# Optimization experiments

Hardware: AMD Instinct MI355X
Metric: run time of the kernel (lower is better)

The kernel has to match this reference:

```python
import jax, jax.numpy as jnp
from jax import lax
import numpy as np

D_MODEL = 2048
BATCH = 4
SEQ = 2048
DEPTH = 2

HEAD_DIM = 128
N_MIX_HEADS = D_MODEL // HEAD_DIM
A_HEADS = N_MIX_HEADS // 4
B_HEADS = (N_MIX_HEADS - A_HEADS) // 2
C_HEADS = N_MIX_HEADS - A_HEADS - B_HEADS
C_KV_HEADS = 2
A_KEY_DIM = 128
A_CHUNK = 16
DILATED_PATTERNS = ((128, 1), (512, 4), (2048, 16))
C_WINDOW = 128
BLOCK = 128
ROPE_THETA = 500000.0
ROPE_DIM = HEAD_DIM // 4
D_FF = 5632
CONV_WIDTH = 3
LN_EPS = 1e-5
ALPHA = (2 * DEPTH) ** 0.25
BETA = (8 * DEPTH) ** -0.25

A_KEY_WIDTH = A_HEADS * A_KEY_DIM
A_WIDTH = A_HEADS * HEAD_DIM
B_WIDTH = B_HEADS * HEAD_DIM
C_WIDTH = C_HEADS * HEAD_DIM
C_KV_WIDTH = C_KV_HEADS * HEAD_DIM
MIX_WIDTH = A_WIDTH + B_WIDTH + C_WIDTH
PROJ_SIZES = (A_KEY_WIDTH, A_KEY_WIDTH, A_WIDTH, A_WIDTH,
              B_WIDTH, B_WIDTH, B_WIDTH,
              C_WIDTH, C_KV_WIDTH, C_KV_WIDTH)
VALUE_BLOCKS = (2, 6, 9)


def layer_norm(x, g, b):
    xf = x.astype(jnp.float32)
    mu = jnp.mean(xf, -1, keepdims=True)
    var = jnp.mean(jnp.square(xf - mu), -1, keepdims=True)
    return ((xf - mu) * lax.rsqrt(var + LN_EPS) * g.astype(jnp.float32) + b.astype(jnp.float32)).astype(x.dtype)


def rms_norm(x, g):
    xf = x.astype(jnp.float32)
    return xf * lax.rsqrt(jnp.mean(jnp.square(xf), -1, keepdims=True) + LN_EPS) * g.astype(jnp.float32)


def rope_tables(seq):
    inv = ROPE_THETA ** (-jnp.arange(0, ROPE_DIM, 2, dtype=jnp.float32) / ROPE_DIM)
    ang = jnp.arange(seq, dtype=jnp.float32)[:, None] * inv[None, :]
    return jnp.cos(ang), jnp.sin(ang)


def partial_rope(x, cos, sin):
    half = ROPE_DIM // 2
    xr = x[..., :ROPE_DIM].astype(jnp.float32)
    x1, x2 = xr[..., :half], xr[..., half:]
    rot = jnp.concatenate([x1 * cos - x2 * sin, x2 * cos + x1 * sin], -1)
    return jnp.concatenate([rot.astype(x.dtype), x[..., ROPE_DIM:]], -1)


def banded_attention(q, k, v, max_lag, sink=None):
    b, h, L, dh = q.shape
    nb = -(-L // BLOCK)
    pad = nb * BLOCK - L
    padw = ((0, 0), (0, 0), (0, pad), (0, 0))
    qb = jnp.pad(q, padw).reshape(b, h, nb, BLOCK, dh)
    kb = jnp.pad(k, padw).reshape(b, h, nb, BLOCK, dh)
    vb = jnp.pad(v, padw).reshape(b, h, nb, BLOCK, dh)
    shift = ((0, 0), (0, 0), (1, 0), (0, 0), (0, 0))
    kk = jnp.concatenate([jnp.pad(kb, shift)[:, :, :-1], kb], axis=3)
    vv = jnp.concatenate([jnp.pad(vb, shift)[:, :, :-1], vb], axis=3)
    s = jnp.einsum('bhnqd,bhnkd->bhnqk', qb, kk, preferred_element_type=jnp.float32) * (dh ** -0.5)
    r = jnp.arange(BLOCK)[:, None]
    c = jnp.arange(2 * BLOCK)[None, :]
    lag = BLOCK + r - c
    kpos = (jnp.arange(nb)[:, None, None] - 1) * BLOCK + c[None]
    valid = ((lag >= 0) & (lag <= max_lag))[None] & (kpos >= 0)
    s = jnp.where(valid, s, -jnp.inf)
    m = jnp.max(s, -1)
    if sink is not None:
        sk = sink.astype(jnp.float32)[None, :, None, None]
        m = jnp.maximum(m, sk)
    e = jnp.exp(s - m[..., None])
    denom = jnp.sum(e, -1)
    if sink is not None:
        denom = denom + jnp.exp(sk - m)
    out = jnp.einsum('bhnqk,bhnkd->bhnqd', e, vv.astype(jnp.float32)) / denom[..., None]
    lse = m + jnp.log(denom)
    out = out.reshape(b, h, nb * BLOCK, dh)[:, :, :L].astype(q.dtype)
    return out, lse.reshape(b, h, nb * BLOCK)[:, :, :L]


def dilated_attention(q, k, v):
    b, h, S, dh = q.shape
    outs, lses = [], []
    for window, dil in DILATED_PATTERNS:
        L = S // dil
        def split(t):
            return t.reshape(b, h, L, dil, dh).transpose(0, 1, 3, 2, 4).reshape(b, h * dil, L, dh)
        o, lse = banded_attention(split(q), split(k), split(v), window // dil)
        outs.append(o.reshape(b, h, dil, L, dh).transpose(0, 1, 3, 2, 4).reshape(b, h, S, dh))
        lses.append(lse.reshape(b, h, dil, L).transpose(0, 1, 3, 2).reshape(b, h, S))
    w = jax.nn.softmax(jnp.stack(lses, 0), axis=0)
    out = jnp.einsum('pbhs,pbhsd->bhsd', w, jnp.stack(outs, 0).astype(jnp.float32))
    return out.astype(q.dtype)


def hgrn2(q, f_logit, i, g, lb, norm_w):
    b, S, _ = q.shape
    n = S // A_CHUNK
    def chunks(t, dim):
        return t.astype(jnp.float32).reshape(b, n, A_CHUNK, A_HEADS, dim).transpose(0, 3, 1, 2, 4)
    qc = jax.nn.silu(chunks(q, A_KEY_DIM))
    fg = lb.astype(jnp.float32).reshape(A_HEADS, 1, 1, A_KEY_DIM) + \
        (1.0 - lb.astype(jnp.float32).reshape(A_HEADS, 1, 1, A_KEY_DIM)) * jax.nn.sigmoid(chunks(f_logit, A_KEY_DIM))
    kc = 1.0 - fg
    vc = chunks(i, HEAD_DIM)
    bcum = jnp.cumsum(jnp.log(fg), axis=3)
    causal = jnp.tril(jnp.ones((A_CHUNK, A_CHUNK), dtype=bool))
    diff = bcum[:, :, :, :, None, :] - bcum[:, :, :, None, :, :]
    decay = jnp.exp(jnp.where(causal[:, :, None], diff, -jnp.inf))
    att = jnp.einsum('bhnik,bhnjk,bhnijk->bhnij', qc, kc, decay)
    o_intra = jnp.einsum('bhnij,bhnjv->bhniv', att, vc)
    blast = bcum[:, :, :, -1:, :]
    upd = jnp.einsum('bhnck,bhncv->bhnkv', kc * jnp.exp(blast - bcum), vc)
    cdec = jnp.exp(blast[:, :, :, 0, :])
    def step(state, inp):
        dec, u = inp
        return dec[..., None] * state + u, state
    s0 = jnp.zeros((b, A_HEADS, A_KEY_DIM, HEAD_DIM), jnp.float32)
    _, s_prev = lax.scan(step, s0, (jnp.moveaxis(cdec, 2, 0), jnp.moveaxis(upd, 2, 0)))
    s_prev = jnp.moveaxis(s_prev, 0, 2)
    o_inter = jnp.einsum('bhnck,bhnkv->bhncv', qc * jnp.exp(bcum), s_prev)
    o = (o_intra + o_inter).transpose(0, 2, 3, 1, 4).reshape(b, S, A_HEADS, HEAD_DIM)
    o = rms_norm(o, norm_w).reshape(b, S, A_WIDTH)
    return (o * jax.nn.silu(g.astype(jnp.float32))).astype(q.dtype)


def mixer_sublayer(x, w_in, lb, a_norm_w, c_sink, w_out, cos, sin):
    b, S, _ = x.shape
    proj = x @ w_in
    idx = [int(t) for t in np.cumsum(PROJ_SIZES)[:-1]]
    qA, fA, iA, gA, qB, kB, vB, qC, kC, vC = jnp.split(proj, idx, axis=-1)
    def heads(t, nh):
        return t.reshape(b, S, nh, HEAD_DIM).transpose(0, 2, 1, 3)
    def merge(t):
        return t.transpose(0, 2, 1, 3).reshape(b, S, -1)
    oA = hgrn2(qA, fA, iA, gA, lb, a_norm_w)
    oB = dilated_attention(partial_rope(heads(qB, B_HEADS), cos, sin),
                           partial_rope(heads(kB, B_HEADS), cos, sin), heads(vB, B_HEADS))
    rep = C_HEADS // C_KV_HEADS
    kCh = jnp.repeat(partial_rope(heads(kC, C_KV_HEADS), cos, sin), rep, axis=1)
    vCh = jnp.repeat(heads(vC, C_KV_HEADS), rep, axis=1)
    oC, _ = banded_attention(partial_rope(heads(qC, C_HEADS), cos, sin), kCh, vCh, C_WINDOW - 1, c_sink)
    mixed = jnp.concatenate([oA, merge(oB), merge(oC)], axis=-1)
    return mixed @ w_out


def conv_ffn(x, w_gate, w_up, conv_w, conv_b, w_down):
    S = x.shape[1]
    g = x @ w_gate
    u = x @ w_up
    gp = jnp.pad(g, ((0, 0), (CONV_WIDTH - 1, 0), (0, 0)))
    gc = conv_b
    for j in range(CONV_WIDTH):
        gc = gc + conv_w[j] * gp[:, j:j + S]
    return (jax.nn.silu(gc) * u) @ w_down


def setup_inputs(seed: int = 0) -> dict:
    key = jax.random.key(seed)
    ks = jax.random.split(key, 24)
    f32 = jnp.float32
    x = jax.random.normal(ks[0], (BATCH, SEQ, D_MODEL), f32)
    blocks = []
    for j, size in enumerate(PROJ_SIZES):
        w = jax.random.normal(ks[1 + j], (DEPTH, D_MODEL, size), f32) * D_MODEL ** -0.5
        if j in VALUE_BLOCKS:
            w = w * BETA
        blocks.append(w)
    w_in = jnp.concatenate(blocks, axis=-1)
    lb_logits = jax.random.normal(ks[11], (DEPTH, A_KEY_WIDTH), f32)
    a_norm_w = 1.0 + 0.02 * jax.random.normal(ks[12], (DEPTH, HEAD_DIM), f32)
    c_sinks = jax.random.normal(ks[13], (DEPTH, C_HEADS), f32)
    w_out = jax.random.normal(ks[14], (DEPTH, MIX_WIDTH, D_MODEL), f32) * (MIX_WIDTH ** -0.5) * BETA
    ln1_g = 1.0 + 0.02 * jax.random.normal(ks[15], (DEPTH, D_MODEL), f32)
    ln1_b = 0.02 * jax.random.normal(ks[16], (DEPTH, D_MODEL), f32)
    w_gate = jax.random.normal(ks[17], (DEPTH, D_MODEL, D_FF), f32) * D_MODEL ** -0.5
    w_up = jax.random.normal(ks[18], (DEPTH, D_MODEL, D_FF), f32) * (D_MODEL ** -0.5) * BETA
    conv_w = jax.random.normal(ks[19], (DEPTH, CONV_WIDTH, D_FF), f32) * CONV_WIDTH ** -0.5
    conv_b = 0.02 * jax.random.normal(ks[20], (DEPTH, D_FF), f32)
    w_down = jax.random.normal(ks[21], (DEPTH, D_FF, D_MODEL), f32) * (D_FF ** -0.5) * BETA
    ln2_g = 1.0 + 0.02 * jax.random.normal(ks[22], (DEPTH, D_MODEL), f32)
    ln2_b = 0.02 * jax.random.normal(ks[23], (DEPTH, D_MODEL), f32)
    return {"x": x, "w_in": w_in, "lb_logits": lb_logits, "a_norm_w": a_norm_w, "c_sinks": c_sinks,
            "w_out": w_out, "ln1_g": ln1_g, "ln1_b": ln1_b, "w_gate": w_gate, "w_up": w_up,
            "conv_w": conv_w, "conv_b": conv_b, "w_down": w_down, "ln2_g": ln2_g, "ln2_b": ln2_b}


def reference(x, w_in, lb_logits, a_norm_w, c_sinks, w_out, ln1_g, ln1_b, w_gate, w_up,
              conv_w, conv_b, w_down, ln2_g, ln2_b):
    cos, sin = rope_tables(x.shape[1])
    lbs = jnp.cumsum(jax.nn.softmax(lb_logits.astype(jnp.float32), axis=0), axis=0)
    lbs = lbs - lbs[0]
    for l in range(DEPTH):
        y = mixer_sublayer(x, w_in[l], lbs[l], a_norm_w[l], c_sinks[l], w_out[l], cos, sin)
        x = layer_norm(ALPHA * x + y, ln1_g[l], ln1_b[l])
        y = conv_ffn(x, w_gate[l], w_up[l], conv_w[l], conv_b[l], w_down[l])
        x = layer_norm(ALPHA * x + y, ln2_g[l], ln2_b[l])
    return x
```

## Files before the change

### kernel.hip

```cpp
#include <hip/hip_runtime.h>
#include <hip/hip_cooperative_groups.h>
#include <cstdio>
#include <cstdint>
namespace cg = cooperative_groups;
namespace pg8 {
#define PG8_LAS __attribute__((address_space(3)))
typedef unsigned short bf16_t;
typedef short bf16x8 __attribute__((ext_vector_type(8)));
typedef float f32x4 __attribute__((ext_vector_type(4)));
typedef unsigned u32x4 __attribute__((ext_vector_type(4)));
constexpr int BM = 256, BK = 64, HALF = 128, HTB = HALF * BK * 2  , STAGE_BYTES = 8 * HTB, NXCD = 8, WGM = 8;

__host__ __device__ __forceinline__ int lds_byte(int r, int c) { const int st = (r >> 4) * 2 + (c >> 5), rr = r & 15, cc = c & 31, ob = rr * 64 + cc * 2; return st * 1024 + (ob ^ (((ob >> 9) & 1) << 5)); }
__host__ __device__ __forceinline__ void stage_rc(int b, int& R, int& C) { const int st = b / 1024, sb = b % 1024, swz = sb ^ (((sb >> 9) & 1) << 5); R = (st >> 1) * 16 + swz / 64; C = (st & 1) * 32 + (swz % 64) / 2; }
__host__ __device__ __forceinline__ int perm32(int rho) { const int n = rho >> 4, i = rho & 15; return 8 * (i >> 2) + 4 * n + (i & 3); }

struct Unit { int pm, pn; };

struct StaticOrder {
    int nM, nN, nwg, G, c;
    __host__ __device__ void init(int M, int N, int G_, int c_) { nM = M / BM; nN = N / BM; nwg = nM * nN; G = G_; c = c_; }
    __host__ __device__ bool next(int i, Unit& u) const {
        const long L = (long)i * G + c; if (L >= nwg) return false;
        int wgid = (int)L; { const int q = nwg / NXCD, r = nwg % NXCD, xcd = wgid % NXCD, off = wgid / NXCD; wgid = (xcd < r ? xcd * (q + 1) : r * (q + 1) + (xcd - r) * q) + off; }
// ... 340 lines not shown
        for (int j = 0; j < 4; ++j) { const int c = 16 * (wid + i) + 4 * g + j, lag = 128 + r - c; const bool valid = (wid + i < 16) && lag >= 0 && lag <= maxlag && (tk0 + c >= 0);
            const float s = valid ? S[i][j] * scale : -1e30f; S[i][j] = s; mx = fmaxf(mx, s); }
    mx = fmaxf(mx, __shfl_xor(mx, 16)); mx = fmaxf(mx, __shfl_xor(mx, 32));
    if (hasSink) mx = fmaxf(mx, sink);
    float sum = 0.f;
#pragma unroll
    for (int i = 0; i < 10; ++i)
#pragma unroll
        for (int j = 0; j < 4; ++j) { const float p = __expf(S[i][j] - mx); S[i][j] = p; sum += p; }
    sum += __shfl_xor(sum, 16); sum += __shfl_xor(sum, 32);
    if (hasSink) sum += __expf(sink - mx);
    bf16x8 Pf[5];
#pragma unroll
    for (int sl = 0; sl < 5; ++sl) { u32x4 w; w.x = pk2(S[2 * sl][0], S[2 * sl][1]); w.y = pk2(S[2 * sl][2], S[2 * sl][3]); w.z = pk2(S[2 * sl + 1][0], S[2 * sl + 1][1]); w.w = pk2(S[2 * sl + 1][2], S[2 * sl + 1][3]); Pf[sl] = __builtin_bit_cast(bf16x8, w); }
    const float inv = 1.f / sum;
#pragma unroll
    for (int dt = 0; dt < 8; ++dt) { f32x4 acc = {0.f, 0.f, 0.f, 0.f}; const int d = 16 * dt + l15;
#pragma unroll
        for (int sl = 0; sl < 5; ++sl) { const int k0 = (wid + 2 * sl) < 15 ? (wid + 2 * sl) : 15, k1 = (wid + 2 * sl + 1) < 15 ? (wid + 2 * sl + 1) : 15;
            const u32x2 lo = *(const LAS u32x2*)(Vs + d * VROW + (16 * k0 + 4 * g) * 2), hi = *(const LAS u32x2*)(Vs + d * VROW + (16 * k1 + 4 * g) * 2);
            u32x4 w; w.x = lo.x; w.y = lo.y; w.z = hi.x; w.w = hi.y;
            acc = __builtin_amdgcn_mfma_f32_16x16x32_bf16(__builtin_bit_cast(bf16x8, w), Pf[sl], acc, 0, 0, 0); }
        acc = acc * inv; u32x2 w; w.x = pk2(acc[0], acc[1]); w.y = pk2(acc[2], acc[3]);
        *(u32x2*)(out + qrow * ldo + ocol + 16 * dt + 4 * g) = w; }
    if (lsep && g == 0) lsep[qrow * 6] = mx + __logf(sum);
    __syncthreads();
}

constexpr int HG_QT = 0, HG_KH = 17408, HG_V = 34816, HG_KT = 52224, HG_EB = 68608, HG_BUF = 70656;
struct HgRegs { u32x4 q[2], k[2], v[2], t[2], e; };
__device__ __forceinline__ void hgrn_load(HgRegs& R, const bf16_t* QTg, const bf16_t* KHg, const bf16_t* KTg, const float* EBg, const bf16_t* proj, int b, int h, int r, int tid) {
    const size_t row0 = (size_t)b * SEQ + 64 * r; const size_t c0 = row0 >> 4;
#pragma unroll
    for (int i = 0; i < 2; ++i) { const int e = tid + 512 * i, row = e >> 4, ch = e & 15;
        R.q[i] = *(const u32x4*)(QTg + (row0 + row) * 512 + h * 128 + ch * 8);
        R.k[i] = *(const u32x4*)(KHg + (row0 + row) * 512 + h * 128 + ch * 8);
        R.v[i] = *(const u32x4*)(proj + (row0 + row) * INW + 1024 + h * 128 + ch * 8);
        const int chk = e >> 8, wi = e & 255;
        R.t[i] = *(const u32x4*)(KTg + ((c0 + chk) * 512 + h * 128) * 16 + wi * 8); }
    R.e = (u32x4){0u, 0u, 0u, 0u};
    if (tid < 128) { const int chk = tid >> 5, wi = tid & 31; R.e = *(const u32x4*)(EBg + (c0 + chk) * 512 + h * 128 + wi * 4); }
}
__device__ __forceinline__ void hgrn_store(const HgRegs& R, LAS unsigned char* base, int tid) {
#pragma unroll
    for (int i = 0; i < 2; ++i) { const int e = tid + 512 * i, row = e >> 4, ch = e & 15;
        *(LAS u32x4*)(base + HG_QT + row * 272 + ch * 16) = R.q[i];
        *(LAS u32x4*)(base + HG_KH + row * 272 + ch * 16) = R.k[i];
        *(LAS u32x4*)(base + HG_V + row * 272 + ch * 16) = R.v[i];
        *(LAS u32x4*)(base + HG_KT + e * 16) = R.t[i]; }
    if (tid < 128) *(LAS u32x4*)(base + HG_EB + tid * 16) = R.e;
}
__device__ __forceinline__ void hgrn_compute(LAS unsigned char* base, f32x4 (&S)[8], float* oA, int b, int h, int r, int wid, int lane) {
    const int l15 = lane & 15, g = lane >> 4;
#pragma unroll 1
    for (int ch = 0; ch < 4; ++ch) {
        bf16x8 Qf[4], Kf[4];
#pragma unroll
        for (int p = 0; p < 4; ++p) { const int off = ((16 * ch + l15) * 136 + 32 * p + 4 * g) * 2;
            const u32x2 a = *(const LAS u32x2*)(base + HG_QT + off), a2 = *(const LAS u32x2*)(base + HG_QT + off + 32);
            const u32x2 c = *(const LAS u32x2*)(base + HG_KH + off), c2 = *(const LAS u32x2*)(base + HG_KH + off + 32);
            u32x4 w; w.x = a.x; w.y = a.y; w.z = a2.x; w.w = a2.y; Qf[p] = __builtin_bit_cast(bf16x8, w);
            w.x = c.x; w.y = c.y; w.z = c2.x; w.w = c2.y; Kf[p] = __builtin_bit_cast(bf16x8, w); }
        f32x4 att = {0.f, 0.f, 0.f, 0.f};
#pragma unroll
        for (int p = 0; p < 4; ++p) att = __builtin_amdgcn_mfma_f32_16x16x32_bf16(Kf[p], Qf[p], att, 0, 0, 0);
#pragma unroll
        for (int j = 0; j < 4; ++j) att[j] = (4 * g + j <= l15) ? att[j] : 0.f;
        u32x2 aw; aw.x = pk2(att[0], att[1]); aw.y = pk2(att[2], att[3]);
        const bf16x4 attA = __builtin_bit_cast(bf16x4, aw);
        const LAS bf16_t* vp = (const LAS bf16_t*)(base + HG_V + (16 * ch + 4 * g) * 272 + (16 * wid + l15) * 2);
        u32x2 vw; vw.x = (unsigned)vp[0] | ((unsigned)vp[136] << 16); vw.y = (unsigned)vp[272] | ((unsigned)vp[408] << 16);
        const bf16x4 Vf = __builtin_bit_cast(bf16x4, vw);
        f32x4 o = {0.f, 0.f, 0.f, 0.f};
        o = __builtin_amdgcn_mfma_f32_16x16x16bf16_1k(attA, Vf, o, 0, 0, 0);
#pragma unroll
        for (int p = 0; p < 4; ++p) { u32x4 w; w.x = pk2(S[2 * p][0], S[2 * p][1]); w.y = pk2(S[2 * p][2], S[2 * p][3]); w.z = pk2(S[2 * p + 1][0], S[2 * p + 1][1]); w.w = pk2(S[2 * p + 1][2], S[2 * p + 1][3]);
            o = __builtin_amdgcn_mfma_f32_16x16x32_bf16(Qf[p], __builtin_bit_cast(bf16x8, w), o, 0, 0, 0); }
#pragma unroll
        for (int kt = 0; kt < 8; ++kt) { const f32x4 eb = *(const LAS f32x4*)(base + HG_EB + (ch * 128 + 16 * kt + 4 * g) * 4);
            const bf16x4 Kt = __builtin_bit_cast(bf16x4, *(const LAS u32x2*)(base + HG_KT + (ch * 128 + 16 * kt + l15) * 32 + 8 * g));
            S[kt] = __builtin_amdgcn_mfma_f32_16x16x16bf16_1k(Kt, Vf, S[kt] * eb, 0, 0, 0); }
        float* op = oA + (size_t)(b * SEQ + 64 * r + 16 * ch + 4 * g) * 512 + h * 128 + 16 * wid + l15;
#pragma unroll
        for (int j = 0; j < 4; ++j) op[(size_t)j * 512] = o[j];
    }
}
__device__ __forceinline__ void hgrn_block(LAS unsigned char* lds, const bf16_t* QTg, const bf16_t* KHg, const bf16_t* KTg, const float* EBg, const bf16_t* proj, float* oA, int b, int h, int tid, int wid, int lane) {
    f32x4 S[8];
#pragma unroll
    for (int i = 0; i < 8; ++i) S[i] = (f32x4){0.f, 0.f, 0.f, 0.f};
    HgRegs R;
    hgrn_load(R, QTg, KHg, KTg, EBg, proj, b, h, 0, tid);
    hgrn_store(R, lds, tid);
    __syncthreads();
#pragma unroll 1
    for (int r = 0; r < 32; ++r) {
        if (r + 1 < 32) hgrn_load(R, QTg, KHg, KTg, EBg, proj, b, h, r + 1, tid);
        hgrn_compute(lds + (r & 1) * HG_BUF, S, oA, b, h, r, wid, lane);
        if (r + 1 < 32) hgrn_store(R, lds + ((r + 1) & 1) * HG_BUF, tid);
        __syncthreads();
    }
}
__global__ void __launch_bounds__(NTHR, 2) fwd_megakernel(Ptrs P) {
    extern __shared__ __attribute__((aligned(16))) unsigned char lds_raw[];
    cg::grid_group grid = cg::this_grid();
    LAS unsigned char* lds = (LAS unsigned char*)lds_raw;
    int tid_ = threadIdx.x; asm volatile("" : "+v"(tid_));
    int tid = tid_, lane = tid & 63, wid = __builtin_amdgcn_readfirstlane(tid >> 6);
#define RETID() do { tid_ = threadIdx.x; asm volatile("" : "+v"(tid_)); tid = tid_; lane = tid & 63; wid = __builtin_amdgcn_readfirstlane(tid >> 6); } while (0)
    const int G = gridDim.x, bx = blockIdx.x;
    const int NGW = G * NWAVES;
#define gw (bx * NWAVES + wid)
    unsigned char* ws = P.ws;
    float* rope = (float*)(ws + WS_ROPE); float* lbs = (float*)(ws + WS_LBS);
    bf16_t* Win_t = (bf16_t*)(ws + WS_WIN); bf16_t* Wout_t = (bf16_t*)(ws + WS_WOUT); bf16_t* Wgu_t = (bf16_t*)(ws + WS_WGU); bf16_t* Wdn_t = (bf16_t*)(ws + WS_WDN);
    bf16_t* xb = (bf16_t*)(ws + WS_XB); float* xres = (float*)(ws + WS_XRES);
    bf16_t* proj = (bf16_t*)(ws + WS_PROJ); bf16_t* mixed = (bf16_t*)(ws + WS_MIXED); bf16_t* oBp = (bf16_t*)(ws + WS_OBP); float* oA = (float*)(ws + WS_OA); float* lseB = (float*)(ws + WS_LSE);
    bf16_t* gu = (bf16_t*)(ws + WS_GU);
    bf16_t* QTg = (bf16_t*)(ws + WS_QT); bf16_t* KHg = (bf16_t*)(ws + WS_KH); bf16_t* KTg = (bf16_t*)(ws + WS_KT); float* EBg = (float*)(ws + WS_EB);
    float* Z = P.out;

    convert_weights(P, 0, gw, NGW, lane);
    {
        const float* x = P.in[0];
        for (size_t i = (size_t)bx * NTHR + tid; i < (size_t)M_TOK * DM / 8; i += (size_t)G * NTHR) {
            const f32x4 a = *(const f32x4*)(x + i * 8), c = *(const f32x4*)(x + i * 8 + 4);
            u32x4 w; w.x = pk2(a[0], a[1]); w.y = pk2(a[2], a[3]); w.z = pk2(c[0], c[1]); w.w = pk2(c[2], c[3]);
            *(u32x4*)(xb + i * 8) = w; }
        const double CF[16] = {0.15915494309189535, 0.0700865215877985, 0.03086376340470123, 0.013591370636193905, 0.005985185712713705, 0.002635675898667414, 0.001160663641240061, 0.0005111175045375439,
                               0.00022507907903927653, 9.911730936901935e-05, 4.364795279280289e-05, 1.9221100684944863e-05, 8.464330808241401e-06, 3.727408601915352e-06, 1.6414262627950345e-06, 7.228293068832865e-07};
        for (int i = bx * NTHR + tid; i < SEQ * 16; i += G * NTHR) { const int pos = i >> 4, fi = i & 15;
            double cf = CF[0];
#pragma unroll
            for (int q = 1; q < 16; ++q) cf = (fi == q) ? CF[q] : cf;
            double rev = (double)pos * cf; rev -= __builtin_floor(rev); const float rv = (float)rev;
            rope[pos * 32 + fi] = __builtin_amdgcn_cosf(rv); rope[pos * 32 + 16 + fi] = __builtin_amdgcn_sinf(rv); }
        if (bx == 0) { const float* lg = P.in[2]; const float l0 = lg[tid], l1 = lg[512 + tid]; lbs[tid] = 0.f; lbs[512 + tid] = 1.f / (1.f + __expf(l0 - l1)); }
    }
    grid.sync();

#pragma unroll 1
    for (int l = 0; l < 2; ++l) {
        const float* resid = (l == 0) ? P.in[0] : xres;
        {
            pg8::Gemm g{xb, Win_t, M_TOK, INW, DM, DM}; pg8::StaticOrder S; S.init(M_TOK, INW, G, bx);
            pg8::EpiProj E{proj, INW, rope, QTg, KHg, KTg, EBg, lbs + l * 512};
            pg8::gemm_phase<pg8::EpiProj, pg8::StaticOrder, true, true>(lds, g, S, E);
        }
        grid.sync();
        RETID();
        {
            const int NH = (G > 32) ? 16 : 0;
            if (bx < NH || NH == 0) {
                for (int it = bx; it < 16; it += (NH ? NH : G)) hgrn_block(lds, QTg, KHg, KTg, EBg, proj, oA, it >> 2, it & 3, tid, wid, lane);
            }
            if (bx >= NH) {
                const float* sinks = P.in[4] + l * 6;
                for (int it = bx - NH; it < 1536; it += G - NH) {
                    const int type = it / 384, j = it % 384;
                    int b = j / 96, h = (j % 96) / 16, rr = j % 16;
                    if (type == 0) {
                        attn_item(lds, proj, b, 4352 + h * 128, 5120 + (h / 3) * 128, 5376 + (h / 3) * 128, 1, 0, rr, 127, true, sinks[h], mixed, DM, 1280 + h * 128, nullptr, tid, wid, lane);
                    } else {
                        const int p = type - 1; int dil, res, nb;
                        if (p == 0) { dil = 1; res = 0; nb = rr; } else if (p == 1) { dil = 4; res = rr >> 2; nb = rr & 3; } else { dil = 16; res = rr; nb = 0; }
                        attn_item(lds, proj, b, 2048 + h * 128, 2816 + h * 128, 3584 + h * 128, dil, res, nb, 128, false, 0.f, oBp + (size_t)p * M_TOK * 768, 768, h * 128, lseB + (size_t)p * M_TOK * 6 + h, tid, wid, lane);
                    }
                }
            }
        }
        grid.sync();
        RETID();
        {
            const float* nw = P.in[3] + l * 128;
            for (int row = gw; row < M_TOK; row += NGW) {
                { const float* op = oA + (size_t)row * 512 + 8 * lane; const f32x4 a = *(const f32x4*)op, c = *(const f32x4*)(op + 4);
                  float ss = (a[0] * a[0] + a[1] * a[1]) + (a[2] * a[2] + a[3] * a[3]) + (c[0] * c[0] + c[1] * c[1]) + (c[2] * c[2] + c[3] * c[3]);
                  ss += __shfl_xor(ss, 1); ss += __shfl_xor(ss, 2); ss += __shfl_xor(ss, 4); ss += __shfl_xor(ss, 8);
                  const float rstd = 1.f / sqrtf(ss * (1.f / 128.f) + LN_EPS);
                  const u32x4 gv = *(const u32x4*)(proj + (size_t)row * INW + 1536 + 8 * lane);
                  const f32x4 n0 = *(const f32x4*)(nw + (8 * lane & 127)), n1 = *(const f32x4*)(nw + (8 * lane & 127) + 4);
                  float o[8];
#pragma unroll
                  for (int i = 0; i < 8; ++i) { const float gg = __uint_as_float((i & 1) ? (gv[i >> 1] & 0xffff0000u) : (gv[i >> 1] << 16)); const float ov = (i < 4 ? a[i] : c[i - 4]), nn = (i < 4 ? n0[i] : n1[i - 4]);
                      o[i] = ov * rstd * nn * (gg / (1.f + __expf(-gg))); }
                  u32x4 w; w.x = pk2(o[0], o[1]); w.y = pk2(o[2], o[3]); w.z = pk2(o[4], o[5]); w.w = pk2(o[6], o[7]);
                  *(u32x4*)(mixed + (size_t)row * DM + 8 * lane) = w; }
#pragma unroll
                for (int rep = 0; rep < 2; ++rep) { const int chn = lane + 64 * rep;
                    if (chn < 96) { const int h = chn >> 4;
                        const float l0 = lseB[(size_t)row * 6 + h], l1 = lseB[((size_t)M_TOK + row) * 6 + h], l2 = lseB[((size_t)2 * M_TOK + row) * 6 + h];
                        const float mm = fmaxf(l0, fmaxf(l1, l2)); float w0 = __expf(l0 - mm), w1 = __expf(l1 - mm), w2 = __expf(l2 - mm); const float iw = 1.f / (w0 + w1 + w2); w0 *= iw; w1 *= iw; w2 *= iw;
                        const u32x4 a = *(const u32x4*)(oBp + (size_t)row * 768 + 8 * chn), c = *(const u32x4*)(oBp + ((size_t)M_TOK + row) * 768 + 8 * chn), d = *(const u32x4*)(oBp + ((size_t)2 * M_TOK + row) * 768 + 8 * chn);
                        u32x4 w;
#pragma unroll
                        for (int q = 0; q < 4; ++q) { const float lo = w0 * __uint_as_float(a[q] << 16) + w1 * __uint_as_float(c[q] << 16) + w2 * __uint_as_float(d[q] << 16);
                            const float hi = w0 * __uint_as_float(a[q] & 0xffff0000u) + w1 * __uint_as_float(c[q] & 0xffff0000u) + w2 * __uint_as_float(d[q] & 0xffff0000u); w[q] = pk2(lo, hi); }
                        *(u32x4*)(mixed + (size_t)row * DM + 512 + 8 * chn) = w; } }
            }
        }
        grid.sync();
        {
            pg8::Gemm g{mixed, Wout_t, M_TOK, DM, DM, DM}; pg8::StaticOrder S; S.init(M_TOK, DM, G, bx);
            pg8::EpiZ E{resid, Z, ALPHA};
            pg8::gemm_phase<pg8::EpiZ, pg8::StaticOrder, true, true>(lds, g, S, E);
        }
        grid.sync();
        RETID();
        for (int row = gw; row < M_TOK; row += NGW) ln_row(Z + (size_t)row * DM, P.in[6] + l * DM, P.in[7] + l * DM, xres + (size_t)row * DM, xb + (size_t)row * DM, lane);
        grid.sync();
        {
            pg8::Gemm g{xb, Wgu_t, M_TOK, GUW, DM, DM}; pg8::StaticOrder S; S.init(M_TOK, GUW, G, bx);
            pg8::EpiStore E{gu, GUW};
            pg8::gemm_phase<pg8::EpiStore, pg8::StaticOrder, true, true>(lds, g, S, E);
        }
        grid.sync();
        RETID();
        {
            const float* cw = P.in[10] + (size_t)l * 3 * FF; const float* cb = P.in[11] + (size_t)l * FF;
            for (int it = gw; it < 256 * 11; it += NGW) { const int rb = it / 11, cgp = it % 11, c0 = 512 * cgp + 8 * lane, m0 = 32 * rb;
                float w0[8], w1[8], w2[8], bb[8], g2[8], g1[8];
#pragma unroll
                for (int i = 0; i < 8; ++i) { w0[i] = cw[c0 + i]; w1[i] = cw[FF + c0 + i]; w2[i] = cw[2 * FF + c0 + i]; bb[i] = cb[c0 + i]; g2[i] = 0.f; g1[i] = 0.f; }
                if ((m0 & (SEQ - 1)) != 0) { const u32x4 a = *(const u32x4*)(gu + (size_t)(m0 - 2) * GUW + c0), c = *(const u32x4*)(gu + (size_t)(m0 - 1) * GUW + c0);
#pragma unroll
                    for (int q = 0; q < 4; ++q) { g2[2 * q] = __uint_as_float(a[q] << 16); g2[2 * q + 1] = __uint_as_float(a[q] & 0xffff0000u); g1[2 * q] = __uint_as_float(c[q] << 16); g1[2 * q + 1] = __uint_as_float(c[q] & 0xffff0000u); } }
#pragma unroll 4
                for (int i = 0; i < 32; ++i) { bf16_t* rp = gu + (size_t)(m0 + i) * GUW + c0; const u32x4 a = *(const u32x4*)rp, uu = *(const u32x4*)(rp + FF);
                    float g0[8], hh[8];
#pragma unroll
                    for (int q = 0; q < 4; ++q) { g0[2 * q] = __uint_as_float(a[q] << 16); g0[2 * q + 1] = __uint_as_float(a[q] & 0xffff0000u); }
#pragma unroll
                    for (int q = 0; q < 8; ++q) { const float gc = bb[q] + w0[q] * g2[q] + w1[q] * g1[q] + w2[q] * g0[q]; const float uv = __uint_as_float((q & 1) ? (uu[q >> 1] & 0xffff0000u) : (uu[q >> 1] << 16));
                        hh[q] = gc / (1.f + __expf(-gc)) * uv; g2[q] = g1[q]; g1[q] = g0[q]; }
                    u32x4 w; w.x = pk2(hh[0], hh[1]); w.y = pk2(hh[2], hh[3]); w.z = pk2(hh[4], hh[5]); w.w = pk2(hh[6], hh[7]);
                    *(u32x4*)(rp + FF) = w; }
            }
        }
        grid.sync();
        {
            pg8::Gemm g{gu + FF, Wdn_t, M_TOK, DM, FF, GUW}; pg8::StaticOrder S; S.init(M_TOK, DM, G, bx);
            pg8::EpiZ E{xres, Z, ALPHA};
            pg8::gemm_phase<pg8::EpiZ, pg8::StaticOrder, true, true>(lds, g, S, E);
        }
        grid.sync();
        RETID();
        if (l == 0) {
            for (int row = gw; row < M_TOK; row += NGW) ln_row(Z + (size_t)row * DM, P.in[13], P.in[14], xres + (size_t)row * DM, xb + (size_t)row * DM, lane);
            convert_weights(P, 1, gw, NGW, lane);
            grid.sync();
        } else {
            for (int row = gw; row < M_TOK; row += NGW) ln_row(Z + (size_t)row * DM, P.in[13] + DM, P.in[14] + DM, Z + (size_t)row * DM, nullptr, lane);
        }
    }
}

extern "C" void kernel_launch(void* const* d_in, const int* in_sizes, int n_in, void* d_out, int out_size, void* d_ws, size_t ws_size, hipStream_t stream) {
    static int grid_blocks = 0;
    if (grid_blocks == 0) {
        if (n_in != 15 || ws_size < WS_END) { fprintf(stderr, "kernel_launch: unexpected n_in %d / ws_size %zu\n", n_in, ws_size); grid_blocks = -1; return; }
        int dev = 0, cus = 0, per_cu = 0;
        hipGetDevice(&dev); hipDeviceGetAttribute(&cus, hipDeviceAttributeMultiprocessorCount, dev);
        hipFuncSetAttribute((const void*)fwd_megakernel, hipFuncAttributeMaxDynamicSharedMemorySize, LDS_BYTES);
        hipOccupancyMaxActiveBlocksPerMultiprocessor(&per_cu, (const void*)fwd_megakernel, NTHR, LDS_BYTES);
        if (per_cu < 1) { fprintf(stderr, "kernel_launch: occupancy query says %d blocks/CU\n", per_cu); per_cu = 1; }
        grid_blocks = cus;
        (void)hipGetLastError();
    }
    if (grid_blocks < 0) return;
    Ptrs p{};
    for (int i = 0; i < 15; ++i) p.in[i] = (const float*)d_in[i];
    p.out = (float*)d_out; p.ws = (unsigned char*)d_ws;
    void* args[] = {&p};
    hipError_t e = hipLaunchCooperativeKernel((const void*)fwd_megakernel, dim3(grid_blocks), dim3(NTHR), args, LDS_BYTES, stream);
    if (e != hipSuccess) fprintf(stderr, "cooperative launch failed: %s (grid %d)\n", hipGetErrorString(e), grid_blocks);
}
```

Measured before the change: 2.790 ms.

## Replace grid.sync with hierarchical XCD barrier and restructure HGRN chunk compute

Swaps the cooperative-groups grid barrier for a two-level barrier: blocks first synchronize within their XCD via atomics, then one leader per XCD meets at a top-level counter. The aim is to cut cross-die atomic traffic on each of the many phase barriers. It also splits the HGRN chunk loop into two unrolled passes so loads and MFMAs can overlap, and recomputes the workspace base through an opaque asm to limit register pressure. It adds probe macros for phase masking and repetition, plus a per-launch memset of the barrier words; the memset adds a small extra operation and the spin barrier carries timeout and correctness risk.

```diff
diff --git a/kernel.hip b/kernel.hip
--- a/kernel.hip
+++ b/kernel.hip
@@ -416,37 +416,50 @@
 }
 __device__ __forceinline__ void hgrn_compute(LAS unsigned char* base, f32x4 (&S)[8], float* oA, int b, int h, int r, int wid, int lane) {
     const int l15 = lane & 15, g = lane >> 4;
-#pragma unroll 1
+    bf16x4 Vf[4]; f32x4 o[4];
+#pragma unroll
     for (int ch = 0; ch < 4; ++ch) {
-        bf16x8 Qf[4], Kf[4];
+        bf16x8 Kf[4], Qf[4];
 #pragma unroll
         for (int p = 0; p < 4; ++p) { const int off = ((16 * ch + l15) * 136 + 32 * p + 4 * g) * 2;
             const u32x2 a = *(const LAS u32x2*)(base + HG_QT + off), a2 = *(const LAS u32x2*)(base + HG_QT + off + 32);
             const u32x2 c = *(const LAS u32x2*)(base + HG_KH + off), c2 = *(const LAS u32x2*)(base + HG_KH + off + 32);
             u32x4 w; w.x = a.x; w.y = a.y; w.z = a2.x; w.w = a2.y; Qf[p] = __builtin_bit_cast(bf16x8, w);
             w.x = c.x; w.y = c.y; w.z = c2.x; w.w = c2.y; Kf[p] = __builtin_bit_cast(bf16x8, w); }
+        const LAS bf16_t* vp = (const LAS bf16_t*)(base + HG_V + (16 * ch + 4 * g) * 272 + (16 * wid + l15) * 2);
+        u32x2 vw; vw.x = (unsigned)vp[0] | ((unsigned)vp[136] << 16); vw.y = (unsigned)vp[272] | ((unsigned)vp[408] << 16);
+        Vf[ch] = __builtin_bit_cast(bf16x4, vw);
         f32x4 att = {0.f, 0.f, 0.f, 0.f};
 #pragma unroll
         for (int p = 0; p < 4; ++p) att = __builtin_amdgcn_mfma_f32_16x16x32_bf16(Kf[p], Qf[p], att, 0, 0, 0);
 #pragma unroll
         for (int j = 0; j < 4; ++j) att[j] = (4 * g + j <= l15) ? att[j] : 0.f;
         u32x2 aw; aw.x = pk2(att[0], att[1]); aw.y = pk2(att[2], att[3]);
-        const bf16x4 attA = __builtin_bit_cast(bf16x4, aw);
-        const LAS bf16_t* vp = (const LAS bf16_t*)(base + HG_V + (16 * ch + 4 * g) * 272 + (16 * wid + l15) * 2);
-        u32x2 vw; vw.x = (unsigned)vp[0] | ((unsigned)vp[136] << 16); vw.y = (unsigned)vp[272] | ((unsigned)vp[408] << 16);
-        const bf16x4 Vf = __builtin_bit_cast(bf16x4, vw);
-        f32x4 o = {0.f, 0.f, 0.f, 0.f};
-        o = __builtin_amdgcn_mfma_f32_16x16x16bf16_1k(attA, Vf, o, 0, 0, 0);
+        o[ch] = __builtin_amdgcn_mfma_f32_16x16x16bf16_1k(__builtin_bit_cast(bf16x4, aw), Vf[ch], (f32x4){0.f, 0.f, 0.f, 0.f}, 0, 0, 0);
+        asm volatile("" ::: "memory");
+    }
+#pragma unroll
+    for (int ch = 0; ch < 4; ++ch) {
+        f32x4 eb[8]; bf16x4 Kt[8]; bf16x8 Qf[4];
+#pragma unroll
+        for (int p = 0; p < 4; ++p) { const int off = ((16 * ch + l15) * 136 + 32 * p + 4 * g) * 2;
+            const u32x2 a = *(const LAS u32x2*)(base + HG_QT + off), a2 = *(const LAS u32x2*)(base + HG_QT + off + 32);
+            u32x4 w; w.x = a.x; w.y = a.y; w.z = a2.x; w.w = a2.y; Qf[p] = __builtin_bit_cast(bf16x8, w); }
+#pragma unroll
+        for (int kt = 0; kt < 8; ++kt) { eb[kt] = *(const LAS f32x4*)(base + HG_EB + (ch * 128 + 16 * kt + 4 * g) * 4);
+            Kt[kt] = __builtin_bit_cast(bf16x4, *(const LAS u32x2*)(base + HG_KT + (ch * 128 + 16 * kt + l15) * 32 + 8 * g)); }
+        f32x4 o2 = {0.f, 0.f, 0.f, 0.f};
 #pragma unroll
         for (int p = 0; p < 4; ++p) { u32x4 w; w.x = pk2(S[2 * p][0], S[2 * p][1]); w.y = pk2(S[2 * p][2], S[2 * p][3]); w.z = pk2(S[2 * p + 1][0], S[2 * p + 1][1]); w.w = pk2(S[2 * p + 1][2], S[2 * p + 1][3]);
-            o = __builtin_amdgcn_mfma_f32_16x16x32_bf16(Qf[p], __builtin_bit_cast(bf16x8, w), o, 0, 0, 0); }
-#pragma unroll
-        for (int kt = 0; kt < 8; ++kt) { const f32x4 eb = *(const LAS f32x4*)(base + HG_EB + (ch * 128 + 16 * kt + 4 * g) * 4);
-            const bf16x4 Kt = __builtin_bit_cast(bf16x4, *(const LAS u32x2*)(base + HG_KT + (ch * 128 + 16 * kt + l15) * 32 + 8 * g));
-            S[kt] = __builtin_amdgcn_mfma_f32_16x16x16bf16_1k(Kt, Vf, S[kt] * eb, 0, 0, 0); }
+            if (p & 1) o2 = __builtin_amdgcn_mfma_f32_16x16x32_bf16(Qf[p], __builtin_bit_cast(bf16x8, w), o2, 0, 0, 0);
+            else o[ch] = __builtin_amdgcn_mfma_f32_16x16x32_bf16(Qf[p], __builtin_bit_cast(bf16x8, w), o[ch], 0, 0, 0); }
+#pragma unroll
+        for (int kt = 0; kt < 8; ++kt) S[kt] = __builtin_amdgcn_mfma_f32_16x16x16bf16_1k(Kt[kt], Vf[ch], S[kt] * eb[kt], 0, 0, 0);
+        const f32x4 ov = o[ch] + o2;
         float* op = oA + (size_t)(b * SEQ + 64 * r + 16 * ch + 4 * g) * 512 + h * 128 + 16 * wid + l15;
 #pragma unroll
-        for (int j = 0; j < 4; ++j) op[(size_t)j * 512] = o[j];
+        for (int j = 0; j < 4; ++j) op[(size_t)j * 512] = ov[j];
+        asm volatile("" ::: "memory");
     }
 }
 __device__ __forceinline__ void hgrn_block(LAS unsigned char* lds, const bf16_t* QTg, const bf16_t* KHg, const bf16_t* KTg, const float* EBg, const bf16_t* proj, float* oA, int b, int h, int tid, int wid, int lane) {
@@ -465,6 +478,94 @@
         __syncthreads();
     }
 }
+typedef __attribute__((address_space(1))) unsigned gu32;
+#define XB_TMO      128
+#define XB_XCNT(j)  (256  + 64 * (j))
+#define XB_XSUB(j)  (1280 + 64 * (j))
+#define XB_XGEN(j)  (2304 + 64 * (j))
+#define XB_TOP      3328
+#define XB_TOPGEN   3392
+#define XCD_BAR_WORDS 3456
+#define XB_SPIN_CAP (1u << 18)
+
+__device__ __forceinline__ unsigned xb_ld(unsigned* p)              { return __hip_atomic_load(p, __ATOMIC_RELAXED, __HIP_MEMORY_SCOPE_AGENT); }
+__device__ __forceinline__ unsigned xb_add(unsigned* p, unsigned v) { return __hip_atomic_fetch_add(p, v, __ATOMIC_RELAXED, __HIP_MEMORY_SCOPE_AGENT); }
+__device__ __forceinline__ unsigned xb_xcc_id() { return (unsigned)__builtin_amdgcn_s_getreg((3 << 11) | 20) & 0xFu; }
+#define XB_SPIN(cond, bar) do { unsigned _sp = 0; while (cond) { __builtin_amdgcn_s_sleep(1); \
+    if ((++_sp & 255u) == 0u) { if (xb_ld(&(bar)[XB_TMO])) break; if (_sp > XB_SPIN_CAP) { atomicAdd(&(bar)[XB_TMO], 1u); break; } } } } while (0)
+
+struct XcdBarrier {
+    unsigned* bar; unsigned x;
+    volatile LAS unsigned* st;
+};
+
+__device__ __forceinline__ XcdBarrier xcd_barrier_post(unsigned* bar, volatile LAS unsigned* st) {
+    XcdBarrier b; b.bar = bar; b.x = xb_xcc_id(); b.st = st;
+    if (threadIdx.x == 0) (void)xb_add(&bar[XB_XCNT(b.x)], 1u);
+    return b;
+}
+__device__ __forceinline__ void xcd_barrier_complete(unsigned* bar, unsigned x, unsigned& nloc, unsigned& nx) {
+    const unsigned G = gridDim.x * gridDim.y * gridDim.z;
+    unsigned sum, cnt, mine, sp = 0u;
+    for (;;) {
+        sum = 0u; cnt = 0u; mine = 0u;
+#pragma unroll
+        for (unsigned j = 0; j < 16; ++j) { const unsigned c = xb_ld(&bar[XB_XCNT(j)]); sum += c; cnt += (c > 0u) ? 1u : 0u; mine = (j == x) ? c : mine; }
+        if (sum == G) break;
+        __builtin_amdgcn_s_sleep(1);
+        if ((++sp & 255u) == 0u) { if (xb_ld(&bar[XB_TMO])) break; if (sp > XB_SPIN_CAP) { atomicAdd(&bar[XB_TMO], 1u); break; } }
+    }
+    nloc = mine > 0u ? mine : 1u; nx = cnt > 0u ? cnt : 1u;
+}
+
+__device__ __forceinline__ void xcd_barrier(const XcdBarrier& b) {
+    asm volatile("s_waitcnt vmcnt(0)" ::: "memory");
+    __syncthreads();
+    if (threadIdx.x == 0) {
+        unsigned* bar = b.bar;
+        __builtin_amdgcn_s_waitcnt(0);
+        unsigned nloc = b.st[0], nx = b.st[1];
+        if (nloc == 0u) { xcd_barrier_complete(bar, b.x, nloc, nx); b.st[0] = nloc; b.st[1] = nx; }
+        const unsigned old = xb_add(&bar[XB_XSUB(b.x)], 1u);
+        const unsigned gen = old / nloc;
+        if (old + 1u == (gen + 1u) * nloc) {
+            __builtin_amdgcn_fence(__ATOMIC_RELEASE, "agent");
+            asm volatile("s_waitcnt vmcnt(0)" ::: "memory");
+            const unsigned og = xb_add(&bar[XB_TOP], 1u);
+            const unsigned tg = og / nx;
+            if (og + 1u == (tg + 1u) * nx) xb_add(&bar[XB_TOPGEN], 1u);
+            else XB_SPIN(xb_ld(&bar[XB_TOPGEN]) == tg, bar);
+            __builtin_amdgcn_fence(__ATOMIC_ACQUIRE, "agent");
+            xb_add(&bar[XB_XGEN(b.x)], 1u);
+            asm volatile("s_waitcnt vmcnt(0)" ::: "memory");
+        } else {
+            XB_SPIN(xb_ld(&bar[XB_XGEN(b.x)]) == gen, bar);
+            __builtin_amdgcn_fence(__ATOMIC_ACQUIRE, "agent");
+            asm volatile("s_waitcnt vmcnt(0)" ::: "memory");
+        }
+    }
+    __syncthreads();
+}
+
+#ifndef PHASE_MASK
+#define PHASE_MASK 0xffff
+#endif
+#ifndef PROBE_ATT
+#define PROBE_ATT 1
+#endif
+#ifndef PROBE_HG
+#define PROBE_HG 1
+#endif
+#ifndef PROBE_P2A
+#define PROBE_P2A 1
+#endif
+#ifndef PROBE_SYNC
+#define PROBE_SYNC 1
+#endif
+#ifndef PROBE_CVT
+#define PROBE_CVT 1
+#endif
+#define GSYNC() do { for (int s_ = 0; s_ < PROBE_SYNC; ++s_) xcd_barrier(xbar); } while (0)
 __global__ void __launch_bounds__(NTHR, 2) fwd_megakernel(Ptrs P) {
     extern __shared__ __attribute__((aligned(16))) unsigned char lds_raw[];
     cg::grid_group grid = cg::this_grid();
@@ -473,24 +574,39 @@
     int tid = tid_, lane = tid & 63, wid = __builtin_amdgcn_readfirstlane(tid >> 6);
 #define RETID() do { tid_ = threadIdx.x; asm volatile("" : "+v"(tid_)); tid = tid_; lane = tid & 63; wid = __builtin_amdgcn_readfirstlane(tid >> 6); } while (0)
     const int G = gridDim.x, bx = blockIdx.x;
+    if (tid_ < 32) ((LAS unsigned*)(lds + 141312))[tid_] = 0u;
+    __syncthreads();
+    const XcdBarrier xbar = xcd_barrier_post((unsigned*)P.ws, (volatile LAS unsigned*)(lds + 141312 + 32));
     const int NGW = G * NWAVES;
 #define gw (bx * NWAVES + wid)
-    unsigned char* ws = P.ws;
-    float* rope = (float*)(ws + WS_ROPE); float* lbs = (float*)(ws + WS_LBS);
-    bf16_t* Win_t = (bf16_t*)(ws + WS_WIN); bf16_t* Wout_t = (bf16_t*)(ws + WS_WOUT); bf16_t* Wgu_t = (bf16_t*)(ws + WS_WGU); bf16_t* Wdn_t = (bf16_t*)(ws + WS_WDN);
-    bf16_t* xb = (bf16_t*)(ws + WS_XB); float* xres = (float*)(ws + WS_XRES);
-    bf16_t* proj = (bf16_t*)(ws + WS_PROJ); bf16_t* mixed = (bf16_t*)(ws + WS_MIXED); bf16_t* oBp = (bf16_t*)(ws + WS_OBP); float* oA = (float*)(ws + WS_OA); float* lseB = (float*)(ws + WS_LSE);
-    bf16_t* gu = (bf16_t*)(ws + WS_GU);
-    bf16_t* QTg = (bf16_t*)(ws + WS_QT); bf16_t* KHg = (bf16_t*)(ws + WS_KH); bf16_t* KTg = (bf16_t*)(ws + WS_KT); float* EBg = (float*)(ws + WS_EB);
-    float* Z = P.out;
-
-    convert_weights(P, 0, gw, NGW, lane);
+#define WSB() ({ size_t z_ = 0; asm volatile("" : "+s"(z_)); P.ws + z_; })
+#define rope ((float*)(WSB() + WS_ROPE))
+#define lbs ((float*)(WSB() + WS_LBS))
+#define Win_t ((bf16_t*)(WSB() + WS_WIN))
+#define Wout_t ((bf16_t*)(WSB() + WS_WOUT))
+#define Wgu_t ((bf16_t*)(WSB() + WS_WGU))
+#define Wdn_t ((bf16_t*)(WSB() + WS_WDN))
+#define xb ((bf16_t*)(WSB() + WS_XB))
+#define xres ((float*)(WSB() + WS_XRES))
+#define proj ((bf16_t*)(WSB() + WS_PROJ))
+#define mixed ((bf16_t*)(WSB() + WS_MIXED))
+#define oBp ((bf16_t*)(WSB() + WS_OBP))
+#define oA ((float*)(WSB() + WS_OA))
+#define lseB ((float*)(WSB() + WS_LSE))
+#define gu ((bf16_t*)(WSB() + WS_GU))
+#define QTg ((bf16_t*)(WSB() + WS_QT))
+#define KHg ((bf16_t*)(WSB() + WS_KH))
+#define KTg ((bf16_t*)(WSB() + WS_KT))
+#define EBg ((float*)(WSB() + WS_EB))
+#define Z (P.out)
+
+    for (int c_ = 0; c_ < PROBE_CVT; ++c_) convert_weights(P, 0, gw, NGW, lane);
     {
-        const float* x = P.in[0];
+        const float* x = P.in[0]; bf16_t* const xb_ = xb; float* const rope_ = rope; float* const lbs_ = lbs;
         for (size_t i = (size_t)bx * NTHR + tid; i < (size_t)M_TOK * DM / 8; i += (size_t)G * NTHR) {
             const f32x4 a = *(const f32x4*)(x + i * 8), c = *(const f32x4*)(x + i * 8 + 4);
             u32x4 w; w.x = pk2(a[0], a[1]); w.y = pk2(a[2], a[3]); w.z = pk2(c[0], c[1]); w.w = pk2(c[2], c[3]);
-            *(u32x4*)(xb + i * 8) = w; }
+            *(u32x4*)(xb_ + i * 8) = w; }
         const double CF[16] = {0.15915494309189535, 0.0700865215877985, 0.03086376340470123, 0.013591370636193905, 0.005985185712713705, 0.002635675898667414, 0.001160663641240061, 0.0005111175045375439,
                                0.00022507907903927653, 9.911730936901935e-05, 4.364795279280289e-05, 1.9221100684944863e-05, 8.464330808241401e-06, 3.727408601915352e-06, 1.6414262627950345e-06, 7.228293068832865e-07};
         for (int i = bx * NTHR + tid; i < SEQ * 16; i += G * NTHR) { const int pos = i >> 4, fi = i & 15;
@@ -498,99 +614,107 @@
 #pragma unroll
             for (int q = 1; q < 16; ++q) cf = (fi == q) ? CF[q] : cf;
             double rev = (double)pos * cf; rev -= __builtin_floor(rev); const float rv = (float)rev;
-            rope[pos * 32 + fi] = __builtin_amdgcn_cosf(rv); rope[pos * 32 + 16 + fi] = __builtin_amdgcn_sinf(rv); }
-        if (bx == 0) { const float* lg = P.in[2]; const float l0 = lg[tid], l1 = lg[512 + tid]; lbs[tid] = 0.f; lbs[512 + tid] = 1.f / (1.f + __expf(l0 - l1)); }
+            rope_[pos * 32 + fi] = __builtin_amdgcn_cosf(rv); rope_[pos * 32 + 16 + fi] = __builtin_amdgcn_sinf(rv); }
+        if (bx == 0) { const float* lg = P.in[2]; const float l0 = lg[tid], l1 = lg[512 + tid]; lbs_[tid] = 0.f; lbs_[512 + tid] = 1.f / (1.f + __expf(l0 - l1)); }
     }
     grid.sync();
 
 #pragma unroll 1
     for (int l = 0; l < 2; ++l) {
-        const float* resid = (l == 0) ? P.in[0] : xres;
+        if (PHASE_MASK & (1 << 1))
         {
             pg8::Gemm g{xb, Win_t, M_TOK, INW, DM, DM}; pg8::StaticOrder S; S.init(M_TOK, INW, G, bx);
             pg8::EpiProj E{proj, INW, rope, QTg, KHg, KTg, EBg, lbs + l * 512};
             pg8::gemm_phase<pg8::EpiProj, pg8::StaticOrder, true, true>(lds, g, S, E);
         }
-        grid.sync();
+        GSYNC();
         RETID();
+        if (PHASE_MASK & (1 << 2))
         {
+            for (int rep_ = 0; rep_ < PROBE_P2A; ++rep_) {
             const int NH = (G > 32) ? 16 : 0;
+            unsigned char* const wsl = WSB(); bf16_t* const proj_ = (bf16_t*)(wsl + WS_PROJ); bf16_t* const mixed_ = (bf16_t*)(wsl + WS_MIXED); bf16_t* const oBp_ = (bf16_t*)(wsl + WS_OBP); float* const lseB_ = (float*)(wsl + WS_LSE);
             if (bx < NH || NH == 0) {
-                for (int it = bx; it < 16; it += (NH ? NH : G)) hgrn_block(lds, QTg, KHg, KTg, EBg, proj, oA, it >> 2, it & 3, tid, wid, lane);
+                for (int it = bx; it < 16 * PROBE_HG; it += (NH ? NH : G)) hgrn_block(lds, (bf16_t*)(wsl + WS_QT), (bf16_t*)(wsl + WS_KH), (bf16_t*)(wsl + WS_KT), (float*)(wsl + WS_EB), proj_, (float*)(wsl + WS_OA), (it & 15) >> 2, it & 3, tid, wid, lane);
             }
             if (bx >= NH) {
                 const float* sinks = P.in[4] + l * 6;
                 for (int it = bx - NH; it < 1536; it += G - NH) {
                     const int type = it / 384, j = it % 384;
                     int b = j / 96, h = (j % 96) / 16, rr = j % 16;
-                    if (type == 0) {
-                        attn_item(lds, proj, b, 4352 + h * 128, 5120 + (h / 3) * 128, 5376 + (h / 3) * 128, 1, 0, rr, 127, true, sinks[h], mixed, DM, 1280 + h * 128, nullptr, tid, wid, lane);
-                    } else {
-                        const int p = type - 1; int dil, res, nb;
-                        if (p == 0) { dil = 1; res = 0; nb = rr; } else if (p == 1) { dil = 4; res = rr >> 2; nb = rr & 3; } else { dil = 16; res = rr; nb = 0; }
-                        attn_item(lds, proj, b, 2048 + h * 128, 2816 + h * 128, 3584 + h * 128, dil, res, nb, 128, false, 0.f, oBp + (size_t)p * M_TOK * 768, 768, h * 128, lseB + (size_t)p * M_TOK * 6 + h, tid, wid, lane);
-                    }
+                    int qcol, kcol, vcol, dil = 1, res = 0, nb = rr, maxlag = 128, ldo = 768, ocol = h * 128; bool hs = false; float sk = 0.f; bf16_t* outp; float* lsep = nullptr;
+                    if (type == 0) { qcol = 4352 + h * 128; kcol = 5120 + (h / 3) * 128; vcol = kcol + 256; maxlag = 127; hs = true; sk = sinks[h]; outp = mixed_; ldo = DM; ocol = 1280 + h * 128; }
+                    else { const int p = type - 1; qcol = 2048 + h * 128; kcol = qcol + 768; vcol = qcol + 1536;
+                        if (p == 1) { dil = 4; res = rr >> 2; nb = rr & 3; } else if (p == 2) { dil = 16; res = rr; nb = 0; }
+                        outp = oBp_ + (size_t)p * M_TOK * 768; lsep = lseB_ + (size_t)p * M_TOK * 6 + h; }
+                    for (int ra_ = 0; ra_ < PROBE_ATT; ++ra_) attn_item(lds, proj_, b, qcol, kcol, vcol, dil, res, nb, maxlag, hs, sk, outp, ldo, ocol, lsep, tid, wid, lane);
                 }
             }
-        }
-        grid.sync();
+            }
+        }
+        GSYNC();
         RETID();
+        if (PHASE_MASK & (1 << 3))
         {
             const float* nw = P.in[3] + l * 128;
+            unsigned char* const wsl = WSB(); const bf16_t* const proj_ = (const bf16_t*)(wsl + WS_PROJ); bf16_t* const mixed_ = (bf16_t*)(wsl + WS_MIXED); const bf16_t* const oBp_ = (const bf16_t*)(wsl + WS_OBP); const float* const lseB_ = (const float*)(wsl + WS_LSE); const float* const oA_ = (const float*)(wsl + WS_OA);
             for (int row = gw; row < M_TOK; row += NGW) {
-                { const float* op = oA + (size_t)row * 512 + 8 * lane; const f32x4 a = *(const f32x4*)op, c = *(const f32x4*)(op + 4);
+                { const float* op = oA_ + (size_t)row * 512 + 8 * lane; const f32x4 a = *(const f32x4*)op, c = *(const f32x4*)(op + 4);
                   float ss = (a[0] * a[0] + a[1] * a[1]) + (a[2] * a[2] + a[3] * a[3]) + (c[0] * c[0] + c[1] * c[1]) + (c[2] * c[2] + c[3] * c[3]);
                   ss += __shfl_xor(ss, 1); ss += __shfl_xor(ss, 2); ss += __shfl_xor(ss, 4); ss += __shfl_xor(ss, 8);
                   const float rstd = 1.f / sqrtf(ss * (1.f / 128.f) + LN_EPS);
-                  const u32x4 gv = *(const u32x4*)(proj + (size_t)row * INW + 1536 + 8 * lane);
+                  const u32x4 gv = *(const u32x4*)(proj_ + (size_t)row * INW + 1536 + 8 * lane);
                   const f32x4 n0 = *(const f32x4*)(nw + (8 * lane & 127)), n1 = *(const f32x4*)(nw + (8 * lane & 127) + 4);
                   float o[8];
 #pragma unroll
                   for (int i = 0; i < 8; ++i) { const float gg = __uint_as_float((i & 1) ? (gv[i >> 1] & 0xffff0000u) : (gv[i >> 1] << 16)); const float ov = (i < 4 ? a[i] : c[i - 4]), nn = (i < 4 ? n0[i] : n1[i - 4]);
                       o[i] = ov * rstd * nn * (gg / (1.f + __expf(-gg))); }
                   u32x4 w; w.x = pk2(o[0], o[1]); w.y = pk2(o[2], o[3]); w.z = pk2(o[4], o[5]); w.w = pk2(o[6], o[7]);
-                  *(u32x4*)(mixed + (size_t)row * DM + 8 * lane) = w; }
+                  *(u32x4*)(mixed_ + (size_t)row * DM + 8 * lane) = w; }
 #pragma unroll
                 for (int rep = 0; rep < 2; ++rep) { const int chn = lane + 64 * rep;
                     if (chn < 96) { const int h = chn >> 4;
-                        const float l0 = lseB[(size_t)row * 6 + h], l1 = lseB[((size_t)M_TOK + row) * 6 + h], l2 = lseB[((size_t)2 * M_TOK + row) * 6 + h];
+                        const float l0 = lseB_[(size_t)row * 6 + h], l1 = lseB_[((size_t)M_TOK + row) * 6 + h], l2 = lseB_[((size_t)2 * M_TOK + row) * 6 + h];
                         const float mm = fmaxf(l0, fmaxf(l1, l2)); float w0 = __expf(l0 - mm), w1 = __expf(l1 - mm), w2 = __expf(l2 - mm); const float iw = 1.f / (w0 + w1 + w2); w0 *= iw; w1 *= iw; w2 *= iw;
-                        const u32x4 a = *(const u32x4*)(oBp + (size_t)row * 768 + 8 * chn), c = *(const u32x4*)(oBp + ((size_t)M_TOK + row) * 768 + 8 * chn), d = *(const u32x4*)(oBp + ((size_t)2 * M_TOK + row) * 768 + 8 * chn);
+                        const u32x4 a = *(const u32x4*)(oBp_ + (size_t)row * 768 + 8 * chn), c = *(const u32x4*)(oBp_ + ((size_t)M_TOK + row) * 768 + 8 * chn), d = *(const u32x4*)(oBp_ + ((size_t)2 * M_TOK + row) * 768 + 8 * chn);
                         u32x4 w;
 #pragma unroll
                         for (int q = 0; q < 4; ++q) { const float lo = w0 * __uint_as_float(a[q] << 16) + w1 * __uint_as_float(c[q] << 16) + w2 * __uint_as_float(d[q] << 16);
                             const float hi = w0 * __uint_as_float(a[q] & 0xffff0000u) + w1 * __uint_as_float(c[q] & 0xffff0000u) + w2 * __uint_as_float(d[q] & 0xffff0000u); w[q] = pk2(lo, hi); }
-                        *(u32x4*)(mixed + (size_t)row * DM + 512 + 8 * chn) = w; } }
+                        *(u32x4*)(mixed_ + (size_t)row * DM + 512 + 8 * chn) = w; } }
             }
         }
-        grid.sync();
+        GSYNC();
+        if (PHASE_MASK & (1 << 4))
         {
             pg8::Gemm g{mixed, Wout_t, M_TOK, DM, DM, DM}; pg8::StaticOrder S; S.init(M_TOK, DM, G, bx);
-            pg8::EpiZ E{resid, Z, ALPHA};
+            pg8::EpiZ E{(l == 0) ? P.in[0] : (const float*)xres, Z, ALPHA};
             pg8::gemm_phase<pg8::EpiZ, pg8::StaticOrder, true, true>(lds, g, S, E);
         }
-        grid.sync();
+        GSYNC();
         RETID();
-        for (int row = gw; row < M_TOK; row += NGW) ln_row(Z + (size_t)row * DM, P.in[6] + l * DM, P.in[7] + l * DM, xres + (size_t)row * DM, xb + (size_t)row * DM, lane);
-        grid.sync();
+        { float* const xres_ = xres; bf16_t* const xb_ = xb; for (int row = gw; row < M_TOK; row += NGW) ln_row(Z + (size_t)row * DM, P.in[6] + l * DM, P.in[7] + l * DM, xres_ + (size_t)row * DM, xb_ + (size_t)row * DM, lane); }
+        GSYNC();
+        if (PHASE_MASK & (1 << 5))
         {
             pg8::Gemm g{xb, Wgu_t, M_TOK, GUW, DM, DM}; pg8::StaticOrder S; S.init(M_TOK, GUW, G, bx);
             pg8::EpiStore E{gu, GUW};
             pg8::gemm_phase<pg8::EpiStore, pg8::StaticOrder, true, true>(lds, g, S, E);
         }
-        grid.sync();
+        GSYNC();
         RETID();
+        if (PHASE_MASK & (1 << 6))
         {
-            const float* cw = P.in[10] + (size_t)l * 3 * FF; const float* cb = P.in[11] + (size_t)l * FF;
+            const float* cw = P.in[10] + (size_t)l * 3 * FF; const float* cb = P.in[11] + (size_t)l * FF; bf16_t* const gu_ = gu;
             for (int it = gw; it < 256 * 11; it += NGW) { const int rb = it / 11, cgp = it % 11, c0 = 512 * cgp + 8 * lane, m0 = 32 * rb;
                 float w0[8], w1[8], w2[8], bb[8], g2[8], g1[8];
 #pragma unroll
                 for (int i = 0; i < 8; ++i) { w0[i] = cw[c0 + i]; w1[i] = cw[FF + c0 + i]; w2[i] = cw[2 * FF + c0 + i]; bb[i] = cb[c0 + i]; g2[i] = 0.f; g1[i] = 0.f; }
-                if ((m0 & (SEQ - 1)) != 0) { const u32x4 a = *(const u32x4*)(gu + (size_t)(m0 - 2) * GUW + c0), c = *(const u32x4*)(gu + (size_t)(m0 - 1) * GUW + c0);
+                if ((m0 & (SEQ - 1)) != 0) { const u32x4 a = *(const u32x4*)(gu_ + (size_t)(m0 - 2) * GUW + c0), c = *(const u32x4*)(gu_ + (size_t)(m0 - 1) * GUW + c0);
 #pragma unroll
                     for (int q = 0; q < 4; ++q) { g2[2 * q] = __uint_as_float(a[q] << 16); g2[2 * q + 1] = __uint_as_float(a[q] & 0xffff0000u); g1[2 * q] = __uint_as_float(c[q] << 16); g1[2 * q + 1] = __uint_as_float(c[q] & 0xffff0000u); } }
 #pragma unroll 4
-                for (int i = 0; i < 32; ++i) { bf16_t* rp = gu + (size_t)(m0 + i) * GUW + c0; const u32x4 a = *(const u32x4*)rp, uu = *(const u32x4*)(rp + FF);
+                for (int i = 0; i < 32; ++i) { bf16_t* rp = gu_ + (size_t)(m0 + i) * GUW + c0; const u32x4 a = *(const u32x4*)rp, uu = *(const u32x4*)(rp + FF);
                     float g0[8], hh[8];
 #pragma unroll
                     for (int q = 0; q < 4; ++q) { g0[2 * q] = __uint_as_float(a[q] << 16); g0[2 * q + 1] = __uint_as_float(a[q] & 0xffff0000u); }
@@ -601,18 +725,19 @@
                     *(u32x4*)(rp + FF) = w; }
             }
         }
-        grid.sync();
+        GSYNC();
+        if (PHASE_MASK & (1 << 7))
         {
             pg8::Gemm g{gu + FF, Wdn_t, M_TOK, DM, FF, GUW}; pg8::StaticOrder S; S.init(M_TOK, DM, G, bx);
             pg8::EpiZ E{xres, Z, ALPHA};
             pg8::gemm_phase<pg8::EpiZ, pg8::StaticOrder, true, true>(lds, g, S, E);
         }
-        grid.sync();
+        GSYNC();
         RETID();
         if (l == 0) {
-            for (int row = gw; row < M_TOK; row += NGW) ln_row(Z + (size_t)row * DM, P.in[13], P.in[14], xres + (size_t)row * DM, xb + (size_t)row * DM, lane);
+            { float* const xres_ = xres; bf16_t* const xb_ = xb; for (int row = gw; row < M_TOK; row += NGW) ln_row(Z + (size_t)row * DM, P.in[13], P.in[14], xres_ + (size_t)row * DM, xb_ + (size_t)row * DM, lane); }
             convert_weights(P, 1, gw, NGW, lane);
-            grid.sync();
+            GSYNC();
         } else {
             for (int row = gw; row < M_TOK; row += NGW) ln_row(Z + (size_t)row * DM, P.in[13] + DM, P.in[14] + DM, Z + (size_t)row * DM, nullptr, lane);
         }
@@ -632,6 +757,7 @@
         (void)hipGetLastError();
     }
     if (grid_blocks < 0) return;
+    if (hipMemsetAsync(d_ws, 0, 16384, stream) != hipSuccess) { fprintf(stderr, "memset failed\n"); return; }
     Ptrs p{};
     for (int i = 0; i < 15; ++i) p.in[i] = (const float*)d_in[i];
     p.out = (float*)d_out; p.ws = (unsigned char*)d_ws;
```

Measured after the change: 2.434 ms. 12.8% less time.
